# Optimization experiments

Measured on AMD Instinct MI355X. Metric: run time of the kernel, lower is better.

The kernel has to match this reference:

```python
"""Hybrid decoder trunk: DEPTH layers, each with one parallel-head-group token mixer followed by a convolutional gated MLP.

Each layer:
  h = RMSNorm(x)
  z = h @ W_in                      (single combined projection; columns partitioned between the two head groups)
  group A (GLA, 4 heads): chunked gated linear attention with a low-rank data-dependent forget gate,
          per-head RMSNorm and SiLU output gate
  group B (SWA, 8 query heads / 2 kv heads): sliding-window (128) grouped-query softmax attention with
          QK-norm, ALiBi distance penalty and learned per-head attention sinks, computed in banded 128-blocks
  x = x + concat([o_A, o_B]) @ W_out
  x = x + W_down( SiLU(a) * b ),  [a, b] = causal_depthwise_conv3( RMSNorm(x) @ W_up )

Inputs:  x (BATCH, SEQ, D_MODEL) float32 and per-layer parameters stacked on a leading DEPTH axis.
Output:  (BATCH, SEQ, D_MODEL).
"""
import math
import jax, jax.numpy as jnp
from jax import lax
import numpy as np

D_MODEL = 1024
BATCH = 4
SEQ = 8192
DEPTH = 2

D_MIX = D_MODEL
GLA_HEADS = 4
GLA_DV = D_MIX // 2 // GLA_HEADS
GLA_DK = GLA_DV // 2
GLA_LOWRANK = 16
GLA_TAU = 16.0
GLA_CHUNK = 64
SWA_HEADS = 8
SWA_KV_HEADS = 2
SWA_HD = (D_MIX - GLA_HEADS * GLA_DV) // SWA_HEADS
SWA_WINDOW = 128
D_FF = 2816
CONV_K = 3
EPS = 1e-6

GLA_Q = GLA_HEADS * GLA_DK
GLA_K = GLA_HEADS * GLA_DK
GLA_V = GLA_HEADS * GLA_DV
GLA_R = GLA_HEADS * GLA_DV
SWA_Q = SWA_HEADS * SWA_HD
SWA_K = SWA_KV_HEADS * SWA_HD
SWA_V = SWA_KV_HEADS * SWA_HD
SPLITS = (GLA_Q, GLA_K, GLA_V, GLA_R, GLA_LOWRANK, SWA_Q, SWA_K, SWA_V)
P_IN = sum(SPLITS)


def alibi_slopes(n_heads):
    return np.array([2.0 ** (-8.0 * (h + 1) / n_heads) for h in range(n_heads)], dtype=np.float32)


def rms_norm(x, g):
    xf = x.astype(jnp.float32)
    y = xf * lax.rsqrt(jnp.mean(xf * xf, axis=-1, keepdims=True) + EPS)
    return (y * g.astype(jnp.float32)).astype(x.dtype)


def split_cols(z, sizes):
    idx = np.cumsum(sizes)[:-1].tolist()
    return jnp.split(z, idx, axis=-1)


def gla_chunked(q, k, v, log_a):
    """Causal gated linear attention. q,k,log_a: (B,L,H,dk); v: (B,L,H,dv). Returns (B,L,H,dv) float32.
    S_t = diag(a_t) S_{t-1} + k_t^T v_t ;  o_t = q_t S_t."""
    B, L, H, dk = q.shape
    dv = v.shape[-1]
    C = GLA_CHUNK
    n = L // C

    def chunk(t):
        return t.astype(jnp.float32).reshape(B, n, C, H, t.shape[-1]).transpose(0, 3, 1, 2, 4)

    q, k, v, log_a = chunk(q), chunk(k), chunk(v), chunk(log_a)
    b = jnp.cumsum(log_a, axis=-2)
    b_last = b[..., -1:, :]
    qe = q * jnp.exp(b)
    ke = k * jnp.exp(-b)
    causal = jnp.tril(jnp.ones((C, C), dtype=bool))
    A = jnp.einsum('bhncd,bhnsd->bhncs', qe, ke)
    A = jnp.where(causal, A, 0.0)
    o_intra = jnp.einsum('bhncs,bhnsv->bhncv', A, v)
    kd = k * jnp.exp(b_last - b)
    chunk_state = jnp.einsum('bhncd,bhncv->bhndv', kd, v)
    decay = jnp.exp(b_last[..., 0, :])

    def step(S, inp):
        dec, cs = inp
        return S * dec[..., None] + cs, S

    S0 = jnp.zeros((B, H, dk, dv), jnp.float32)
    _, S_prev = lax.scan(step, S0, (jnp.moveaxis(decay, 2, 0), jnp.moveaxis(chunk_state, 2, 0)))
    S_prev = jnp.moveaxis(S_prev, 0, 2)
    o_inter = jnp.einsum('bhncd,bhndv->bhncv', qe, S_prev)
    o = o_intra + o_inter
    return o.transpose(0, 2, 3, 1, 4).reshape(B, L, H, dv)


def swa_sink_attention(q, k, v, sinks):
    """Causal sliding-window GQA with ALiBi and per-head sinks in banded blocks.
    q: (B,L,Hq,hd); k,v: (B,L,Hkv,hd); sinks: (Hq,). Returns (B,L,Hq*hd) float32."""
    B, L, Hq, hd = q.shape
    Hkv = k.shape[2]
    G = Hq // Hkv
    W = SWA_WINDOW
    nb = L // W
    qb = q.reshape(B, nb, W, Hkv, G, hd)
    kb = k.reshape(B, nb, W, Hkv, hd)
    vb = v.reshape(B, nb, W, Hkv, hd)
    pad = ((0, 0), (1, 0), (0, 0), (0, 0), (0, 0))
    kk = jnp.concatenate([jnp.pad(kb, pad)[:, :-1], kb], axis=2)
    vv = jnp.concatenate([jnp.pad(vb, pad)[:, :-1], vb], axis=2)
    s = jnp.einsum('bnqkgd,bnskd->bnkgqs', qb, kk,
                   preferred_element_type=jnp.float32) * (1.0 / math.sqrt(hd))
    i = jnp.arange(W)[:, None]
    j = jnp.arange(2 * W)[None, :]
    dist = (W + i - j).astype(jnp.float32)
    key_abs = (jnp.arange(nb)[:, None, None] - 1) * W + j[None]
    mask = (dist >= 0) & (dist < W) & (key_abs >= 0)
    slopes = jnp.asarray(alibi_slopes(Hq)).reshape(Hkv, G)
    s = s - slopes[:, :, None, None] * dist
    s = jnp.where(mask[None, :, None, None], s, -jnp.inf)
    sink = sinks.astype(jnp.float32).reshape(Hkv, G)[None, None, :, :, None, None]
    m = jnp.maximum(jnp.max(s, axis=-1, keepdims=True), sink)
    p = jnp.exp(s - m)
    denom = jnp.sum(p, axis=-1, keepdims=True) + jnp.exp(sink - m)
    p = p / denom
    o = jnp.einsum('bnkgqs,bnskd->bnqkgd', p, vv.astype(jnp.float32))
    return o.reshape(B, L, Hq * hd)


def causal_dwconv(u, w, b):
    K = w.shape[0]
    L = u.shape[1]
    up = jnp.pad(u, ((0, 0), (K - 1, 0), (0, 0)))
    out = up[:, 0:L] * w[0]
    for j in range(1, K):
        out = out + up[:, j:j + L] * w[j]
    return out + b


def hybrid_layer(x, mix_norm, w_in, w_alpha2, b_alpha, gla_norm, q_norm, k_norm, sinks,
                 w_out, ffn_norm, w_up, conv_w, conv_b, w_down):
    B, L, _ = x.shape
    dt = x.dtype
    h = rms_norm(x, mix_norm)
    z = h @ w_in
    gq, gk, gv, gr, glr, sq, sk, sv = split_cols(z, SPLITS)

    log_a = jax.nn.log_sigmoid((glr @ w_alpha2 + b_alpha).astype(jnp.float32)) / GLA_TAU
    gq = gq.reshape(B, L, GLA_HEADS, GLA_DK) * (GLA_DK ** -0.5)
    gk = gk.reshape(B, L, GLA_HEADS, GLA_DK)
    gv = gv.reshape(B, L, GLA_HEADS, GLA_DV)
    o_gla = gla_chunked(gq, gk, gv, log_a.reshape(B, L, GLA_HEADS, GLA_DK))
    o_gla = rms_norm(o_gla, gla_norm).reshape(B, L, GLA_V)
    o_gla = (o_gla * jax.nn.silu(gr.astype(jnp.float32))).astype(dt)

    sq = rms_norm(sq.reshape(B, L, SWA_HEADS, SWA_HD), q_norm)
    sk = rms_norm(sk.reshape(B, L, SWA_KV_HEADS, SWA_HD), k_norm)
    sv = sv.reshape(B, L, SWA_KV_HEADS, SWA_HD)
    o_swa = swa_sink_attention(sq, sk, sv, sinks).astype(dt)

    x = x + jnp.concatenate([o_gla, o_swa], axis=-1) @ w_out

    h2 = rms_norm(x, ffn_norm)
    u = causal_dwconv(h2 @ w_up, conv_w, conv_b)
    a, bval = jnp.split(u, 2, axis=-1)
    return x + (jax.nn.silu(a) * bval) @ w_down


def setup_inputs(seed: int = 0) -> dict:
    key = jax.random.key(seed)
    ks = jax.random.split(key, 16)
    f = jnp.float32

    def nrm(k, shape, scale):
        return jax.random.normal(k, shape, f) * scale

    return {
        "x": nrm(ks[0], (BATCH, SEQ, D_MODEL), 1.0),
        "mix_norm": 1.0 + nrm(ks[1], (DEPTH, D_MODEL), 0.02),
        "w_in": nrm(ks[2], (DEPTH, D_MODEL, P_IN), D_MODEL ** -0.5),
        "w_alpha2": nrm(ks[3], (DEPTH, GLA_LOWRANK, GLA_Q), GLA_LOWRANK ** -0.5),
        "b_alpha": nrm(ks[4], (DEPTH, GLA_Q), 0.1),
        "gla_norm": 1.0 + nrm(ks[5], (DEPTH, GLA_DV), 0.02),
        "q_norm": 1.0 + nrm(ks[6], (DEPTH, SWA_HD), 0.02),
        "k_norm": 1.0 + nrm(ks[7], (DEPTH, SWA_HD), 0.02),
        "sinks": nrm(ks[8], (DEPTH, SWA_HEADS), 0.5),
        "w_out": nrm(ks[9], (DEPTH, D_MIX, D_MODEL), (2.0 * D_MIX) ** -0.5),
        "ffn_norm": 1.0 + nrm(ks[10], (DEPTH, D_MODEL), 0.02),
        "w_up": nrm(ks[11], (DEPTH, D_MODEL, 2 * D_FF), D_MODEL ** -0.5),
        "conv_w": nrm(ks[12], (DEPTH, CONV_K, 2 * D_FF), CONV_K ** -0.5),
        "conv_b": nrm(ks[13], (DEPTH, 2 * D_FF), 0.02),
        "w_down": nrm(ks[14], (DEPTH, D_FF, D_MODEL), (2.0 * D_FF) ** -0.5),
    }


def reference(x, mix_norm, w_in, w_alpha2, b_alpha, gla_norm, q_norm, k_norm, sinks,
              w_out, ffn_norm, w_up, conv_w, conv_b, w_down):
    for l in range(DEPTH):
        x = hybrid_layer(x, mix_norm[l], w_in[l], w_alpha2[l], b_alpha[l], gla_norm[l],
                         q_norm[l], k_norm[l], sinks[l], w_out[l], ffn_norm[l], w_up[l],
                         conv_w[l], conv_b[l], w_down[l])
    return x
```

## Files before the change

kernel.hip:

```cpp
#include <hip/hip_runtime.h>
#include <hip/hip_cooperative_groups.h>
#include <cstdio>
#include <cstdint>
namespace cg = cooperative_groups;
namespace pg8 {
#define PG8_LAS __attribute__((address_space(3)))
typedef unsigned short bf16_t;
typedef short bf16x8 __attribute__((ext_vector_type(8)));
typedef float f32x4 __attribute__((ext_vector_type(4)));
typedef unsigned u32x4 __attribute__((ext_vector_type(4)));
constexpr int BM = 256, BK = 64, HALF = 128, HTB = HALF * BK * 2  , STAGE_BYTES = 8 * HTB, NXCD = 8, WGM = 8;

__host__ __device__ __forceinline__ int lds_byte(int r, int c) { const int st = (r >> 4) * 2 + (c >> 5), rr = r & 15, cc = c & 31, ob = rr * 64 + cc * 2; return st * 1024 + (ob ^ (((ob >> 9) & 1) << 5)); }
__host__ __device__ __forceinline__ void stage_rc(int b, int& R, int& C) { const int st = b / 1024, sb = b % 1024, swz = sb ^ (((sb >> 9) & 1) << 5); R = (st >> 1) * 16 + swz / 64; C = (st & 1) * 32 + (swz % 64) / 2; }
__host__ __device__ __forceinline__ int perm32(int rho) { const int n = rho >> 4, i = rho & 15; return 8 * (i >> 2) + 4 * n + (i & 3); }

struct Unit { int pm, pn, ui; };
struct Gemm { const bf16_t* A; const bf16_t* Bt; int M, N, K; };

struct StaticOrder {
    int nM, nN, nwg, G, c;
    __host__ __device__ void init(int M, int N, int G_, int c_) { nM = M / BM; nN = N / BM; nwg = nM * nN; G = G_; c = c_; }
    __host__ __device__ bool next(int i, Unit& u) const {
        const long L = (long)i * G + c; if (L >= nwg) return false;
// ... 460 lines not shown
#pragma unroll
          for (int i = 0; i < 8; ++i) { k0[i] = bflo(kraw[i]) * __expf(bl0 - (b0[i] + o0)); k1[i] = bfhi(kraw[i]) * __expf(bl1 - (b1[i] + o1)); }
          v4u w0, w1; w0.x = cvtpk(k0[0], k0[1]); w0.y = cvtpk(k0[2], k0[3]); w0.z = cvtpk(k0[4], k0[5]); w0.w = cvtpk(k0[6], k0[7]); w1.x = cvtpk(k1[0], k1[1]); w1.y = cvtpk(k1[2], k1[3]); w1.z = cvtpk(k1[4], k1[5]); w1.w = cvtpk(k1[6], k1[7]);
          *(LAS v4u*)(kdT + d0 * 72 + 8 * rg) = w0; *(LAS v4u*)(kdT + (d0 + 1) * 72 + 8 * rg) = w1; }
        if (rg == 0) *(f32x2_t*)(DEC + (size_t)unit * 64 + d0) = (f32x2_t){__expf(bl0), __expf(bl1)};
#pragma unroll
        for (int it = 0; it < 2; ++it) { const int id = t + 256 * it, rp = id >> 4, cg8 = id & 15;
            const v4u w0 = vw[2 * it], w1 = vw[2 * it + 1];
            LAS unsigned* vp = (LAS unsigned*)(vT + (8 * cg8) * 72 + 2 * rp);
            vp[0 * 36] = (w0.x & 0xffff) | (w1.x << 16); vp[1 * 36] = (w0.x >> 16) | (w1.x & 0xffff0000u); vp[2 * 36] = (w0.y & 0xffff) | (w1.y << 16); vp[3 * 36] = (w0.y >> 16) | (w1.y & 0xffff0000u);
            vp[4 * 36] = (w0.z & 0xffff) | (w1.z << 16); vp[5 * 36] = (w0.z >> 16) | (w1.z & 0xffff0000u); vp[6 * 36] = (w0.w & 0xffff) | (w1.w << 16); vp[7 * 36] = (w0.w >> 16) | (w1.w & 0xffff0000u); }
        LDSBAR();
        if (p + G < NUNIT / 2) GA_LOAD(p + G);
        {
            const int fr = t & 15, fq = (t >> 4) & 3;
            bf16x8 Xk[2];
#pragma unroll
            for (int ks = 0; ks < 2; ++ks) Xk[ks] = *(const LAS bf16x8*)(kdT + (16 * seg + fr) * 72 + 32 * ks + 8 * fq);
#pragma unroll
            for (int vb = 0; vb < 8; ++vb) { f32x4 acc = (f32x4){0.f, 0.f, 0.f, 0.f};
#pragma unroll
                for (int ks = 0; ks < 2; ++ks) acc = mfma16(Xk[ks], *(const LAS bf16x8*)(vT + (16 * vb + fr) * 72 + 32 * ks + 8 * fq), acc);
                v2u sw; sw.x = cvtpk(acc[0], acc[1]); sw.y = cvtpk(acc[2], acc[3]); *(v2u*)(ST + (size_t)unit * 8192 + (16 * vb + fr) * 64 + 16 * seg + 4 * fq) = sw; }
        }
        LDSBAR();
    }
#undef GA_LOAD
}

__device__ __forceinline__ void gla_scan_phase(const Args& a, int G) {
    unsigned char* const wsx = arg_ws();
    const unsigned* ST = (const unsigned*)(wsx + WS_ST); const float* DEC = (const float*)(wsx + WS_DEC); unsigned* SP = (unsigned*)(wsx + WS_SP);
    int tid_ = threadIdx.x; asm volatile("" : "+v"(tid_));
    if (tid_ >= 256) return;
    for (int e = blockIdx.x * 256 + tid_; e < 16 * 4096; e += G * 256) {
        const int bh = e >> 12, ep = e & 4095, d = (2 * ep) & 63; float S0 = 0.f, S1 = 0.f;
        const unsigned* stp = ST + (size_t)bh * NCHUNK * 4096 + ep; const float* dp = DEC + (size_t)bh * NCHUNK * 64 + d; unsigned* sp = SP + (size_t)bh * NCHUNK * 4096 + ep;
#pragma unroll 1
        for (int n0 = 0; n0 < NCHUNK; n0 += 32) {
            unsigned cs[32]; float d0[32], d1[32];
#pragma unroll
            for (int j = 0; j < 32; ++j) { cs[j] = stp[(size_t)(n0 + j) * 4096]; const f32x2_t dd = *(const f32x2_t*)(dp + (n0 + j) * 64); d0[j] = dd.x; d1[j] = dd.y; }
#pragma unroll
            for (int j = 0; j < 32; ++j) { sp[(size_t)(n0 + j) * 4096] = cvtpk(S0, S1); S0 = S0 * d0[j] + bflo(cs[j]); S1 = S1 * d1[j] + bfhi(cs[j]); }
        }
    }
}

__device__ __forceinline__ void gla_c_phase(const Args& a, int l, LAS unsigned char* lds, int G) {
    unsigned char* const wsx = arg_ws();
    int tid_ = threadIdx.x; asm volatile("" : "+v"(tid_)); const int tid = tid_, hw = tid >> 8, t = tid & 255, d = t & 63, seg = t >> 6, segs = __builtin_amdgcn_readfirstlane(seg);
    LAS unsigned char* base = lds + hw * 65536;
    LAS float* tot = (LAS float*)base; LAS bf16* qe = (LAS bf16*)(base + 1024); LAS bf16* ke = (LAS bf16*)(base + 10240); LAS bf16* vT = (LAS bf16*)(base + 19456);
    LAS float* Am = (LAS float*)(base + 37888); LAS float* rsum = (LAS float*)(base + 54528);
    const bf16* Z = (const bf16*)(wsx + WS_Z); const float* LA = (const float*)(wsx + WS_LA); const bf16* SP = (const bf16*)(wsx + WS_SP); bf16* OMIX = (bf16*)(wsx + WS_OMIX);
    const float* gnorm = arg_in(5) + l * 128;
    LAS float* gnl = (LAS float*)(lds + 131072);
    if (tid < 128) gnl[tid] = gnorm[tid];
    LDSBAR();
    const int dp = t & 31, rg = t >> 5, d0 = 2 * dp;
    LAS float* tot2 = (LAS float*)(base + 37888);
    f32x2_t lav[8]; unsigned qraw[8], kraw[8]; v4u vw[4];
#define GC_LOAD(pp) do { const int unit_ = 2 * (pp) + hw, n_ = unit_ & (NCHUNK - 1), bh_ = unit_ >> 7, h_ = bh_ & 3, b_ = bh_ >> 2, tok_ = b_ * SEQ + n_ * 64; \
        _Pragma("unroll") for (int i = 0; i < 8; ++i) { const size_t row_ = (size_t)(tok_ + 8 * rg + i); { const unsigned lw_ = *(const unsigned*)((const bf16*)LA + row_ * 256 + h_ * 64 + d0); lav[i] = (f32x2_t){bflo(lw_), bfhi(lw_)}; } qraw[i] = *(const unsigned*)(Z + row_ * ZLD + ZQ + h_ * 64 + d0); kraw[i] = *(const unsigned*)(Z + row_ * ZLD + ZK + h_ * 64 + d0); } \
        _Pragma("unroll") for (int it = 0; it < 4; ++it) { const int id = t + 256 * (it >> 1), row = 2 * (id >> 4) + (it & 1), cg8 = id & 15; vw[it] = *(const v4u*)(Z + (size_t)(tok_ + row) * ZLD + ZV + h_ * 128 + 8 * cg8); } } while (0)
    if ((int)blockIdx.x < NUNIT / 2) GC_LOAD((int)blockIdx.x);
    for (int p = blockIdx.x; p < NUNIT / 2; p += G) {
        const int unit = 2 * p + hw, n = unit & (NCHUNK - 1), bh = unit >> 7, h = bh & 3, b = bh >> 2;
        const int tok0 = b * SEQ + n * 64;
        bf16x8 Xs[8][2]; v2u grw[8];
        { const int fr = t & 15, fq = (t >> 4) & 3;
#pragma unroll
          for (int vb = 0; vb < 8; ++vb) {
#pragma unroll
              for (int ks = 0; ks < 2; ++ks) Xs[vb][ks] = *(const bf16x8*)(SP + (size_t)unit * 8192 + (32 * (vb >> 1) + 8 * (fr >> 2) + 4 * (vb & 1) + (fr & 3)) * 64 + 32 * ks + 8 * fq);
              grw[vb] = *(const v2u*)(Z + (size_t)(tok0 + 16 * seg + fr) * ZLD + ZR + h * 128 + 32 * (vb >> 1) + 8 * fq + 4 * (vb & 1)); } }
        float b0[8], b1[8]; float r0 = 0.f, r1 = 0.f;
#pragma unroll
        for (int i = 0; i < 8; ++i) { r0 += lav[i].x; b0[i] = r0; r1 += lav[i].y; b1[i] = r1; }
        *(LAS f32x2_t*)(tot2 + rg * 64 + d0) = (f32x2_t){r0, r1};
        LDSBAR();
        float o0 = 0.f, o1 = 0.f;
#pragma unroll
        for (int s = 0; s < 8; ++s) { const f32x2_t tv = *(const LAS f32x2_t*)(tot2 + s * 64 + d0); if (s < rg) { o0 += tv.x; o1 += tv.y; } }
#pragma unroll
        for (int i = 0; i < 8; ++i) { const int c = 8 * rg + i; const float bb0 = b0[i] + o0, bb1 = b1[i] + o1;
            *(LAS unsigned*)(qe + c * 72 + d0) = cvtpk(bflo(qraw[i]) * __expf(bb0), bfhi(qraw[i]) * __expf(bb1));
            *(LAS unsigned*)(ke + c * 72 + d0) = cvtpk(bflo(kraw[i]) * __expf(-bb0), bfhi(kraw[i]) * __expf(-bb1)); }
#pragma unroll
        for (int it = 0; it < 2; ++it) { const int id = t + 256 * it, rp = id >> 4, cg8 = id & 15;
            const v4u w0 = vw[2 * it], w1 = vw[2 * it + 1];
            LAS unsigned* vp = (LAS unsigned*)(vT + (8 * cg8) * 72 + 2 * rp);
            vp[0 * 36] = (w0.x & 0xffff) | (w1.x << 16); vp[1 * 36] = (w0.x >> 16) | (w1.x & 0xffff0000u); vp[2 * 36] = (w0.y & 0xffff) | (w1.y << 16); vp[3 * 36] = (w0.y >> 16) | (w1.y & 0xffff0000u);
            vp[4 * 36] = (w0.z & 0xffff) | (w1.z << 16); vp[5 * 36] = (w0.z >> 16) | (w1.z & 0xffff0000u); vp[6 * 36] = (w0.w & 0xffff) | (w1.w << 16); vp[7 * 36] = (w0.w >> 16) | (w1.w & 0xffff0000u); }
        LDSBAR();
        if (p + G < NUNIT / 2) GC_LOAD(p + G);
        {
            const int fr = t & 15, fq = (t >> 4) & 3;
            bf16x8 Yq[2];
#pragma unroll
            for (int ks = 0; ks < 2; ++ks) Yq[ks] = *(const LAS bf16x8*)(qe + (16 * seg + fr) * 72 + 32 * ks + 8 * fq);
            f32x4 sc[4];
#pragma unroll
            for (int sb = 0; sb < 4; ++sb) { sc[sb] = (f32x4){0.f, 0.f, 0.f, 0.f};
                if (sb <= segs) {
#pragma unroll
                    for (int ks = 0; ks < 2; ++ks) sc[sb] = mfma16(*(const LAS bf16x8*)(ke + (16 * sb + fr) * 72 + 32 * ks + 8 * fq), Yq[ks], sc[sb]);
                    if (sb == segs) {
#pragma unroll
                        for (int e = 0; e < 4; ++e) sc[sb][e] = (4 * fq + e <= fr) ? sc[sb][e] : 0.f; }
                } }
            f32x4 o[8];
#pragma unroll
            for (int vb = 0; vb < 8; ++vb) o[vb] = (f32x4){0.f, 0.f, 0.f, 0.f};
#pragma unroll
            for (int k2 = 0; k2 < 2; ++k2) {
                if (2 * k2 <= segs) {
                    const bf16x8 P = mk8(cvtpk(sc[2 * k2][0], sc[2 * k2][1]), cvtpk(sc[2 * k2][2], sc[2 * k2][3]), cvtpk(sc[2 * k2 + 1][0], sc[2 * k2 + 1][1]), cvtpk(sc[2 * k2 + 1][2], sc[2 * k2 + 1][3]));
#pragma unroll
                    for (int vb = 0; vb < 8; ++vb) { const LAS bf16* vp = vT + (32 * (vb >> 1) + 8 * (fr >> 2) + 4 * (vb & 1) + (fr & 3)) * 72 + 32 * k2 + 4 * fq;
                        const v2u lo = *(const LAS v2u*)vp, hi = *(const LAS v2u*)(vp + 16);
                        o[vb] = mfma16(mk8(lo.x, lo.y, hi.x, hi.y), P, o[vb]); }
                } }
#pragma unroll
            for (int ks = 0; ks < 2; ++ks)
#pragma unroll
                for (int vb = 0; vb < 8; ++vb) o[vb] = mfma16(Xs[vb][ks], Yq[ks], o[vb]);
            float ss = 0.f;
#pragma unroll
            for (int vb = 0; vb < 8; ++vb) ss += (o[vb][0] * o[vb][0] + o[vb][1] * o[vb][1]) + (o[vb][2] * o[vb][2] + o[vb][3] * o[vb][3]);
            ss += __shfl_xor(ss, 16); ss += __shfl_xor(ss, 32);
            const float r = rsqrtf(ss * (1.0f / 128.0f) + EPS);
            const size_t tok = (size_t)(tok0 + 16 * seg + fr);
#pragma unroll
            for (int vp2 = 0; vp2 < 4; ++vp2) { const int vc = 32 * vp2 + 8 * fq;
                const v2u g0 = grw[2 * vp2], g1 = grw[2 * vp2 + 1]; const f32x4 n0 = *(const LAS f32x4*)(gnl + vc), n1 = *(const LAS f32x4*)(gnl + vc + 4);
                const f32x4 oa = o[2 * vp2], ob = o[2 * vp2 + 1];
                v4u w; w.x = cvtpk(oa[0] * r * n0[0] * bflo(g0.x), oa[1] * r * n0[1] * bfhi(g0.x)); w.y = cvtpk(oa[2] * r * n0[2] * bflo(g0.y), oa[3] * r * n0[3] * bfhi(g0.y));
                w.z = cvtpk(ob[0] * r * n1[0] * bflo(g1.x), ob[1] * r * n1[1] * bfhi(g1.x)); w.w = cvtpk(ob[2] * r * n1[2] * bflo(g1.y), ob[3] * r * n1[3] * bfhi(g1.y));
                *(v4u*)(OMIX + tok * D + h * 128 + vc) = w; }
        }
        LDSBAR();
    }
#undef GC_LOAD
}

__device__ __forceinline__ void swa_phase(const Args& a, int l, LAS unsigned char* lds, int G) {
    unsigned char* const wsx = arg_ws();
    int tid_ = threadIdx.x; asm volatile("" : "+v"(tid_)); const int tid = tid_, lane = tid & 63, w = tid >> 6, fr0 = lane & 15, fq0 = lane >> 4;
    LAS bf16* Kn = (LAS bf16*)lds; LAS bf16* vT = (LAS bf16*)(lds + 36864);
    const bf16* Z = (const bf16*)(wsx + WS_Z); bf16* OMIX = (bf16*)(wsx + WS_OMIX);
    const float* qn = arg_in(6) + l * 64; const float* kn = arg_in(7) + l * 64; const float* sinks = arg_in(8) + l * 8;
    constexpr float LOG2E = 1.4426950408889634f;
    for (int unit = blockIdx.x; unit < NB * 64 * 2; unit += G) {
        const int kvh = unit & 1, nbk = (unit >> 1) & 63, b = unit >> 7;
        v4u qn0, qn1;
        { const size_t tq = (size_t)b * SEQ + nbk * 128 + 16 * w + fr0; qn0 = *(const v4u*)(Z + tq * ZLD + ZSQ + kvh * 256 + 8 * fq0); qn1 = *(const v4u*)(Z + tq * ZLD + ZSQ + kvh * 256 + 32 + 8 * fq0); }
#ifdef PROBE_SWA_STAGE
        for (int rep_ = 0; rep_ < 2; ++rep_) { if (rep_) LDSBAR();
#endif
        {
            const int j = tid >> 1, hf = tid & 1; int tok = b * SEQ + (nbk - 1) * 128 + j; if (tok < b * SEQ) tok = b * SEQ;
            const v4u* kp = (const v4u*)(Z + (size_t)tok * ZLD + ZSK + kvh * 64 + hf * 32);
            const int jp = tid >> 2, qd = tid & 3; int tv = b * SEQ + (nbk - 1) * 128 + 2 * jp; if (tv < b * SEQ) tv = b * SEQ;
            const v4u* vp0 = (const v4u*)(Z + (size_t)tv * ZLD + ZSV + kvh * 64 + qd * 16); const v4u* vp1 = (const v4u*)(Z + (size_t)(tv + 1) * ZLD + ZSV + kvh * 64 + qd * 16);
            v4u kw[4], va[2], vb[2];
#pragma unroll
            for (int c = 0; c < 4; ++c) kw[c] = kp[c];
            va[0] = vp0[0]; va[1] = vp0[1]; vb[0] = vp1[0]; vb[1] = vp1[1];
            float ss = 0.f;
#pragma unroll
            for (int c = 0; c < 4; ++c) { const float e0 = bflo(kw[c].x), e1 = bfhi(kw[c].x), e2 = bflo(kw[c].y), e3 = bfhi(kw[c].y), e4 = bflo(kw[c].z), e5 = bfhi(kw[c].z), e6 = bflo(kw[c].w), e7 = bfhi(kw[c].w);
                ss += ((e0 * e0 + e1 * e1) + (e2 * e2 + e3 * e3)) + ((e4 * e4 + e5 * e5) + (e6 * e6 + e7 * e7)); }
            ss += __shfl_xor(ss, 1);
            const float r = rsqrtf(ss * (1.0f / 64.0f) + EPS);
#pragma unroll
            for (int c = 0; c < 4; ++c) { const f32x4 g0 = *(const f32x4*)(kn + hf * 32 + 8 * c), g1 = *(const f32x4*)(kn + hf * 32 + 8 * c + 4);
                v4u o; o.x = cvtpk(bflo(kw[c].x) * r * g0[0], bfhi(kw[c].x) * r * g0[1]); o.y = cvtpk(bflo(kw[c].y) * r * g0[2], bfhi(kw[c].y) * r * g0[3]);
                o.z = cvtpk(bflo(kw[c].z) * r * g1[0], bfhi(kw[c].z) * r * g1[1]); o.w = cvtpk(bflo(kw[c].w) * r * g1[2], bfhi(kw[c].w) * r * g1[3]);
                *(LAS v4u*)(Kn + j * 72 + hf * 32 + 8 * c) = o; }
#pragma unroll
            for (int c = 0; c < 2; ++c) { LAS unsigned* vs = (LAS unsigned*)(vT + (qd * 16 + 8 * c) * 264 + 2 * jp); const v4u w0 = va[c], w1 = vb[c];
                vs[0 * 132] = (w0.x & 0xffff) | (w1.x << 16); vs[1 * 132] = (w0.x >> 16) | (w1.x & 0xffff0000u); vs[2 * 132] = (w0.y & 0xffff) | (w1.y << 16); vs[3 * 132] = (w0.y >> 16) | (w1.y & 0xffff0000u);
                vs[4 * 132] = (w0.z & 0xffff) | (w1.z << 16); vs[5 * 132] = (w0.z >> 16) | (w1.z & 0xffff0000u); vs[6 * 132] = (w0.w & 0xffff) | (w1.w << 16); vs[7 * 132] = (w0.w >> 16) | (w1.w & 0xffff0000u); }
        }
#ifdef PROBE_SWA_STAGE
        }
#endif
        LDSBAR();
        const f32x4 qg00 = *(const f32x4*)(qn + 8 * fq0), qg01 = *(const f32x4*)(qn + 8 * fq0 + 4), qg10 = *(const f32x4*)(qn + 32 + 8 * fq0), qg11 = *(const f32x4*)(qn + 32 + 8 * fq0 + 4);
        const f32x4 snk4 = *(const f32x4*)(sinks + kvh * 4);
        bf16x8 Kf[9][2];
#pragma unroll
        for (int sb = 0; sb < 9; ++sb)
#pragma unroll
            for (int ks = 0; ks < 2; ++ks) Kf[sb][ks] = *(const LAS bf16x8*)(Kn + (16 * (w + sb) + fr0) * 72 + 32 * ks + 8 * fq0);
#ifdef PROBE_SWA_HEADS
#pragma unroll 1
        for (int g8 = 0; g8 < 8; ++g8) { const int g = g8 & 3; if (g8 == 4) { const size_t tq = (size_t)b * SEQ + nbk * 128 + 16 * w + fr0; qn0 = *(const v4u*)(Z + tq * ZLD + ZSQ + kvh * 256 + 8 * fq0); qn1 = *(const v4u*)(Z + tq * ZLD + ZSQ + kvh * 256 + 32 + 8 * fq0); }
#else
#pragma unroll 2
        for (int g = 0; g < 4; ++g) {
#endif
            int fr = fr0, fq = fq0; asm volatile("" : "+v"(fr), "+v"(fq));
            const int qh = kvh * 4 + g; const size_t tok = (size_t)b * SEQ + nbk * 128 + 16 * w + fr;
            bf16x8 Yq[2];
            {   const v4u q0 = qn0, q1 = qn1;
                if (g < 3) { qn0 = *(const v4u*)(Z + tok * ZLD + ZSQ + (qh + 1) * 64 + 8 * fq); qn1 = *(const v4u*)(Z + tok * ZLD + ZSQ + (qh + 1) * 64 + 32 + 8 * fq); }
                float qf[16] = {bflo(q0.x), bfhi(q0.x), bflo(q0.y), bfhi(q0.y), bflo(q0.z), bfhi(q0.z), bflo(q0.w), bfhi(q0.w), bflo(q1.x), bfhi(q1.x), bflo(q1.y), bfhi(q1.y), bflo(q1.z), bfhi(q1.z), bflo(q1.w), bfhi(q1.w)};
                float ss = 0.f;
#pragma unroll
                for (int c = 0; c < 16; ++c) ss += qf[c] * qf[c];
                ss += __shfl_xor(ss, 16); ss += __shfl_xor(ss, 32);
                const float r = rsqrtf(ss * (1.0f / 64.0f) + EPS) * (0.125f * LOG2E);
#pragma unroll
                for (int ks = 0; ks < 2; ++ks) { const f32x4 g0 = ks ? qg10 : qg00, g1 = ks ? qg11 : qg01; const float* qq = qf + 8 * ks;
                    Yq[ks] = mk8(cvtpk(qq[0] * r * g0[0], qq[1] * r * g0[1]), cvtpk(qq[2] * r * g0[2], qq[3] * r * g0[3]), cvtpk(qq[4] * r * g1[0], qq[5] * r * g1[1]), cvtpk(qq[6] * r * g1[2], qq[7] * r * g1[3])); }
            }
            f32x4 sc[9];
#pragma unroll
            for (int sb = 0; sb < 9; ++sb) { sc[sb] = (f32x4){0.f, 0.f, 0.f, 0.f};
#pragma unroll
                for (int ks = 0; ks < 2; ++ks) sc[sb] = mfma16(Kf[sb][ks], Yq[ks], sc[sb]); }
            const float slope2 = exp2f(-(float)(qh + 1)) * LOG2E, sink2 = (g == 0 ? snk4[0] : g == 1 ? snk4[1] : g == 2 ? snk4[2] : snk4[3]) * LOG2E;
            const float nb = -slope2 * (float)(128 + fr - 4 * fq);
            const int dq = fr - 4 * fq;
            float mx = sink2;
#pragma unroll
            for (int sb = 0; sb < 9; ++sb) { const bool blk = !(nbk == 0 && w + sb < 8);
#pragma unroll
                for (int e = 0; e < 4; ++e) { const bool ok = blk && (sb == 0 ? (e > dq) : (sb == 8 ? (e <= dq) : true));
                    const float v = ok ? sc[sb][e] + (nb + slope2 * (float)(16 * sb + e)) : -INFINITY; sc[sb][e] = v; mx = fmaxf(mx, v); } }
            mx = fmaxf(mx, __shfl_xor(mx, 16)); mx = fmaxf(mx, __shfl_xor(mx, 32));
            float ls = 0.f;
#pragma unroll
            for (int sb = 0; sb < 9; ++sb)
#pragma unroll
                for (int e = 0; e < 4; ++e) { const float p = __builtin_amdgcn_exp2f(sc[sb][e] - mx); sc[sb][e] = p; ls += p; }
            ls += __shfl_xor(ls, 16); ls += __shfl_xor(ls, 32);
            ls += __builtin_amdgcn_exp2f(sink2 - mx);
            f32x4 o[4];
#pragma unroll
            for (int db = 0; db < 4; ++db) o[db] = (f32x4){0.f, 0.f, 0.f, 0.f};
#pragma unroll
            for (int k2 = 0; k2 < 5; ++k2) {
                const bf16x8 P = (k2 < 4) ? mk8(cvtpk(sc[2 * k2][0], sc[2 * k2][1]), cvtpk(sc[2 * k2][2], sc[2 * k2][3]), cvtpk(sc[(2 * k2 + 1) % 9][0], sc[(2 * k2 + 1) % 9][1]), cvtpk(sc[(2 * k2 + 1) % 9][2], sc[(2 * k2 + 1) % 9][3]))
                                          : mk8(cvtpk(sc[8][0], sc[8][1]), cvtpk(sc[8][2], sc[8][3]), 0u, 0u);
#pragma unroll
                for (int db = 0; db < 4; ++db) { const LAS bf16* vp = vT + (32 * (db >> 1) + 8 * (fr >> 2) + 4 * (db & 1) + (fr & 3)) * 264 + 16 * (w + 2 * k2) + 4 * fq;
                    const v2u lo = *(const LAS v2u*)vp, hi = (k2 < 4) ? *(const LAS v2u*)(vp + 16) : lo;
                    o[db] = mfma16(mk8(lo.x, lo.y, hi.x, hi.y), P, o[db]); }
            }
            const float inv = 1.0f / ls;
#pragma unroll
            for (int kk = 0; kk < 2; ++kk) { v4u wv; wv.x = cvtpk(o[2 * kk][0] * inv, o[2 * kk][1] * inv); wv.y = cvtpk(o[2 * kk][2] * inv, o[2 * kk][3] * inv); wv.z = cvtpk(o[2 * kk + 1][0] * inv, o[2 * kk + 1][1] * inv); wv.w = cvtpk(o[2 * kk + 1][2] * inv, o[2 * kk + 1][3] * inv);
                *(v4u*)(OMIX + tok * D + 512 + qh * 64 + 32 * kk + 8 * fq) = wv; }
        }
        LDSBAR();
    }
}

__device__ __forceinline__ void fixup_units(const pg8::StaticOrder& S) {
    unsigned char* const wsx = arg_ws();
    const float* HP = (const float*)(wsx + WS_HP); const float* HC = (const float*)(wsx + WS_HC); bf16* ACT = (bf16*)(wsx + WS_ACT);
    int tid_ = threadIdx.x; asm volatile("" : "+v"(tid_));
    pg8::Unit u;
    for (int i = 0; S.next(i, u); ++i) {
        const int pm = u.pm;
        if ((pm & 31) == 0) continue;
        for (int idx = tid_; idx < 2 * FF; idx += 512) {
            const int j = idx % FF, r = idx / FF;
            const int pn = j >> 7, jj = j & 127, ia = 256 * pn + jj, ib = ia + 128;
            const float* hp = HP + ((size_t)pm * 2 + r) * FF2; const float* hc = HC + ((size_t)(pm - 1) * 2 + (1 - r)) * FF2;
            const float ua = hp[ia] + hc[ia], ub = hp[ib] + hc[ib];
            ACT[(((size_t)pm * (FF / 64) + (j >> 6)) * 256 + r) * 64 + (j & 63)] = (bf16)f2bf(silu_f(ua) * ub);
        }
    }
    asm volatile("s_waitcnt vmcnt(0)" ::: "memory");
    __syncthreads();
}

#define XB_TMO      128
#define XB_XCNT(j)  (256  + 64 * (j))
#define XB_XSUB(j)  (1280 + 64 * (j))
#define XB_XGEN(j)  (2304 + 64 * (j))
#define XB_TOP      3328
#define XB_TOPGEN   3392
#define XCD_BAR_WORDS 3456
#define XB_SPIN_CAP (1u << 18)

__device__ __forceinline__ unsigned xb_ld(unsigned* p)              { return __hip_atomic_load(p, __ATOMIC_RELAXED, __HIP_MEMORY_SCOPE_AGENT); }
__device__ __forceinline__ unsigned xb_add(unsigned* p, unsigned v) { return __hip_atomic_fetch_add(p, v, __ATOMIC_RELAXED, __HIP_MEMORY_SCOPE_AGENT); }
__device__ __forceinline__ unsigned xb_xcc_id() { return (unsigned)__builtin_amdgcn_s_getreg((3 << 11) | 20) & 0xFu; }
#define XB_SPIN(cond, bar) do { unsigned _sp = 0; while (cond) { __builtin_amdgcn_s_sleep(1); \
    if ((++_sp & 255u) == 0u) { if (xb_ld(&(bar)[XB_TMO])) break; if (_sp > XB_SPIN_CAP) { atomicAdd(&(bar)[XB_TMO], 1u); break; } } } } while (0)

struct XcdBarrier {
    unsigned* bar; unsigned x;
    volatile LAS unsigned* st;
};

__device__ __forceinline__ XcdBarrier xcd_barrier_post(unsigned* bar, volatile LAS unsigned* st) {
    XcdBarrier b; b.bar = bar; b.x = xb_xcc_id(); b.st = st;
    if (threadIdx.x == 0) (void)xb_add(&bar[XB_XCNT(b.x)], 1u);
    return b;
}
__device__ __forceinline__ void xcd_barrier_complete(unsigned* bar, unsigned x, unsigned& nloc, unsigned& nx) {
    const unsigned G = gridDim.x * gridDim.y * gridDim.z;
    unsigned sum, cnt, mine, sp = 0u;
    for (;;) {
        sum = 0u; cnt = 0u; mine = 0u;
#pragma unroll
        for (unsigned j = 0; j < 16; ++j) { const unsigned c = xb_ld(&bar[XB_XCNT(j)]); sum += c; cnt += (c > 0u) ? 1u : 0u; mine = (j == x) ? c : mine; }
        if (sum == G) break;
        __builtin_amdgcn_s_sleep(1);
        if ((++sp & 255u) == 0u) { if (xb_ld(&bar[XB_TMO])) break; if (sp > XB_SPIN_CAP) { atomicAdd(&bar[XB_TMO], 1u); break; } }
    }
    nloc = mine > 0u ? mine : 1u; nx = cnt > 0u ? cnt : 1u;
}

__device__ __forceinline__ void xcd_barrier(const XcdBarrier& b) {
    asm volatile("s_waitcnt vmcnt(0)" ::: "memory");
    __syncthreads();
    if (threadIdx.x == 0) {
        unsigned* bar = b.bar;
        __builtin_amdgcn_s_waitcnt(0);
        unsigned nloc = b.st[0], nx = b.st[1];
        const unsigned old = xb_add(&bar[XB_XSUB(b.x)], 1u);
        const unsigned gen = old / nloc;
        if (old + 1u == (gen + 1u) * nloc) {
            __builtin_amdgcn_fence(__ATOMIC_RELEASE, "agent");
            asm volatile("s_waitcnt vmcnt(0)" ::: "memory");
            const unsigned og = xb_add(&bar[XB_TOP], 1u);
            const unsigned tg = og / nx;
            if (og + 1u == (tg + 1u) * nx) xb_add(&bar[XB_TOPGEN], 1u);
            else XB_SPIN(xb_ld(&bar[XB_TOPGEN]) == tg, bar);
            __builtin_amdgcn_fence(__ATOMIC_ACQUIRE, "agent");
            xb_add(&bar[XB_XGEN(b.x)], 1u);
            asm volatile("s_waitcnt vmcnt(0)" ::: "memory");
        } else {
            XB_SPIN(xb_ld(&bar[XB_XGEN(b.x)]) == gen, bar);
            __builtin_amdgcn_fence(__ATOMIC_ACQUIRE, "agent");
            asm volatile("s_waitcnt vmcnt(0)" ::: "memory");
        }
    }
    __syncthreads();
}

__device__ __forceinline__ void rstd_prefill(const pg8::StaticOrder& S, const float* ssq, LAS float* Rall) {
    int tid = threadIdx.x; asm volatile("" : "+v"(tid));
    pg8::Unit u;
    if (tid < 256) for (int i = 0; S.next(i, u); ++i) Rall[i * 256 + tid] = pg8::row_rstd16(ssq, u.pm * 256 + tid);
    __syncthreads();
}
#ifndef REP_G1
#define REP_G1 1
#endif
#ifndef REP_G6
#define REP_G6 1
#endif
#ifndef REP_P0
#define REP_P0 1
#endif
#ifndef REP_GA
#define REP_GA 1
#endif
#ifndef REP_SWA
#define REP_SWA 1
#endif
#ifndef REP_GB
#define REP_GB 1
#endif
#ifndef REP_GC
#define REP_GC 1
#endif
#ifndef REP_FIX
#define REP_FIX 1
#endif
__global__ void __launch_bounds__(512, 2) hymba_fwd(Args a) {
    extern __shared__ __attribute__((aligned(16))) unsigned char lds_raw[];
    LAS unsigned char* lds = (LAS unsigned char*)lds_raw;
    cg::grid_group grid = cg::this_grid();
    const int G = gridDim.x;
    unsigned char* ws = arg_ws();
    volatile LAS unsigned* bst = (volatile LAS unsigned*)(lds + XOFF + 8192 + 1024);
    if (threadIdx.x < 2) bst[threadIdx.x] = 0u;
    __syncthreads();
    const XcdBarrier bar = xcd_barrier_post((unsigned*)(ws + WS_CTL), bst);
#define GSYNC() do { XcdBarrier b2_ = bar; asm volatile("" : "+s"(b2_.x)); xcd_barrier(b2_); } while (0)
#ifndef SK_P0
    for (int rep = 0; rep < REP_P0; ++rep) p0_prologue(a, lds, G);
#endif
    if (threadIdx.x == 0) { unsigned nloc, nx; xcd_barrier_complete(bar.bar, bar.x, nloc, nx); bst[0] = nloc; bst[1] = nx; }
    __syncthreads();
    if (G == 0x7fffffff) grid.sync();
    GSYNC();
    for (int l = 0; l < DEPTH; ++l) {
#ifndef SK_G1
        {
            unsigned char* const ws = arg_ws();
            pg8::Gemm g{(const pg8::bf16_t*)(ws + WS_XB), (const pg8::bf16_t*)(ws + WS_WIN) + (size_t)l * N_IN * D, T, N_IN, D};
            pg8::StaticOrder S; S.init(T, N_IN, G, (int)blockIdx.x);
            rstd_prefill(S, (const float*)(ws + WS_SSQ), (LAS float*)(lds + RALL_OFF));
            pg8::EpiIn E{(pg8::bf16_t*)(ws + WS_Z), (float*)(ws + WS_LA), (const float*)(ws + WS_SSQ), arg_in(4) + l * 256, (LAS float*)(lds + RALL_OFF), 0};
#ifdef PROBE_G1_NOSTORE
            { pg8::EpiIn E2 = E; E2.nostore = (G > 0); pg8::gemm_phase<pg8::EpiIn, pg8::StaticOrder, true, true, D>(lds, g, S, E2); }
#endif
            for (int rep = 0; rep < REP_G1; ++rep) pg8::gemm_phase<pg8::EpiIn, pg8::StaticOrder, true, true, D>(lds, g, S, E);
        }
#endif
        GSYNC();
#ifndef SK_GA
// ... 82 lines not shown
```

Baseline: 1.930 ms.

## Prefetch next SWA unit's K/V/Q into registers and re-read K fragments from LDS

The sliding-window attention phase now issues the global loads of K, V and the first Q head for the next work unit right after the LDS barrier. Those loads overlap with the current unit's score and softmax compute instead of stalling at the start of each iteration. To make room for the extra prefetch registers, the 18 cached K fragments are dropped and read from LDS inside each head's MFMA loop. This trades register pressure for more LDS reads per head.

```diff
diff --git a/kernel.hip b/kernel.hip
--- a/kernel.hip
+++ b/kernel.hip
@@ -636,22 +636,24 @@
     const bf16* Z = (const bf16*)(wsx + WS_Z); bf16* OMIX = (bf16*)(wsx + WS_OMIX);
     const float* qn = arg_in(6) + l * 64; const float* kn = arg_in(7) + l * 64; const float* sinks = arg_in(8) + l * 8;
     constexpr float LOG2E = 1.4426950408889634f;
+    v4u kw[4], va[2], vb[2], qnx0, qnx1;
+#define SWA_LOAD(uu) do { const int kvh_ = (uu) & 1, nbk_ = ((uu) >> 1) & 63, b_ = (uu) >> 7; \
+        { const int j_ = tid >> 1, hf_ = tid & 1; int tok_ = b_ * SEQ + (nbk_ - 1) * 128 + j_; if (tok_ < b_ * SEQ) tok_ = b_ * SEQ; \
+          const v4u* kp_ = (const v4u*)(Z + (size_t)tok_ * ZLD + ZSK + kvh_ * 64 + hf_ * 32); \
+          const int jp_ = tid >> 2, qd_ = tid & 3; int tv_ = b_ * SEQ + (nbk_ - 1) * 128 + 2 * jp_; if (tv_ < b_ * SEQ) tv_ = b_ * SEQ; \
+          const v4u* vp0_ = (const v4u*)(Z + (size_t)tv_ * ZLD + ZSV + kvh_ * 64 + qd_ * 16); const v4u* vp1_ = (const v4u*)(Z + (size_t)(tv_ + 1) * ZLD + ZSV + kvh_ * 64 + qd_ * 16); \
+          _Pragma("unroll") for (int c = 0; c < 4; ++c) kw[c] = kp_[c]; \
+          va[0] = vp0_[0]; va[1] = vp0_[1]; vb[0] = vp1_[0]; vb[1] = vp1_[1]; } \
+        { const size_t tq_ = (size_t)b_ * SEQ + nbk_ * 128 + 16 * w + fr0; qnx0 = *(const v4u*)(Z + tq_ * ZLD + ZSQ + kvh_ * 256 + 8 * fq0); qnx1 = *(const v4u*)(Z + tq_ * ZLD + ZSQ + kvh_ * 256 + 32 + 8 * fq0); } } while (0)
+    if ((int)blockIdx.x < NB * 64 * 2) SWA_LOAD((int)blockIdx.x);
     for (int unit = blockIdx.x; unit < NB * 64 * 2; unit += G) {
         const int kvh = unit & 1, nbk = (unit >> 1) & 63, b = unit >> 7;
-        v4u qn0, qn1;
-        { const size_t tq = (size_t)b * SEQ + nbk * 128 + 16 * w + fr0; qn0 = *(const v4u*)(Z + tq * ZLD + ZSQ + kvh * 256 + 8 * fq0); qn1 = *(const v4u*)(Z + tq * ZLD + ZSQ + kvh * 256 + 32 + 8 * fq0); }
+        v4u qn0 = qnx0, qn1 = qnx1;
 #ifdef PROBE_SWA_STAGE
         for (int rep_ = 0; rep_ < 2; ++rep_) { if (rep_) LDSBAR();
 #endif
         {
-            const int j = tid >> 1, hf = tid & 1; int tok = b * SEQ + (nbk - 1) * 128 + j; if (tok < b * SEQ) tok = b * SEQ;
-            const v4u* kp = (const v4u*)(Z + (size_t)tok * ZLD + ZSK + kvh * 64 + hf * 32);
-            const int jp = tid >> 2, qd = tid & 3; int tv = b * SEQ + (nbk - 1) * 128 + 2 * jp; if (tv < b * SEQ) tv = b * SEQ;
-            const v4u* vp0 = (const v4u*)(Z + (size_t)tv * ZLD + ZSV + kvh * 64 + qd * 16); const v4u* vp1 = (const v4u*)(Z + (size_t)(tv + 1) * ZLD + ZSV + kvh * 64 + qd * 16);
-            v4u kw[4], va[2], vb[2];
-#pragma unroll
-            for (int c = 0; c < 4; ++c) kw[c] = kp[c];
-            va[0] = vp0[0]; va[1] = vp0[1]; vb[0] = vp1[0]; vb[1] = vp1[1];
+            const int j = tid >> 1, hf = tid & 1, jp = tid >> 2, qd = tid & 3;
             float ss = 0.f;
 #pragma unroll
             for (int c = 0; c < 4; ++c) { const float e0 = bflo(kw[c].x), e1 = bfhi(kw[c].x), e2 = bflo(kw[c].y), e3 = bfhi(kw[c].y), e4 = bflo(kw[c].z), e5 = bfhi(kw[c].z), e6 = bflo(kw[c].w), e7 = bfhi(kw[c].w);
@@ -672,13 +674,9 @@
         }
 #endif
         LDSBAR();
+        if (unit + G < NB * 64 * 2) SWA_LOAD(unit + G);
         const f32x4 qg00 = *(const f32x4*)(qn + 8 * fq0), qg01 = *(const f32x4*)(qn + 8 * fq0 + 4), qg10 = *(const f32x4*)(qn + 32 + 8 * fq0), qg11 = *(const f32x4*)(qn + 32 + 8 * fq0 + 4);
         const f32x4 snk4 = *(const f32x4*)(sinks + kvh * 4);
-        bf16x8 Kf[9][2];
-#pragma unroll
-        for (int sb = 0; sb < 9; ++sb)
-#pragma unroll
-            for (int ks = 0; ks < 2; ++ks) Kf[sb][ks] = *(const LAS bf16x8*)(Kn + (16 * (w + sb) + fr0) * 72 + 32 * ks + 8 * fq0);
 #ifdef PROBE_SWA_HEADS
 #pragma unroll 1
         for (int g8 = 0; g8 < 8; ++g8) { const int g = g8 & 3; if (g8 == 4) { const size_t tq = (size_t)b * SEQ + nbk * 128 + 16 * w + fr0; qn0 = *(const v4u*)(Z + tq * ZLD + ZSQ + kvh * 256 + 8 * fq0); qn1 = *(const v4u*)(Z + tq * ZLD + ZSQ + kvh * 256 + 32 + 8 * fq0); }
@@ -705,7 +703,7 @@
 #pragma unroll
             for (int sb = 0; sb < 9; ++sb) { sc[sb] = (f32x4){0.f, 0.f, 0.f, 0.f};
 #pragma unroll
-                for (int ks = 0; ks < 2; ++ks) sc[sb] = mfma16(Kf[sb][ks], Yq[ks], sc[sb]); }
+                for (int ks = 0; ks < 2; ++ks) sc[sb] = mfma16(*(const LAS bf16x8*)(Kn + (16 * (w + sb) + fr) * 72 + 32 * ks + 8 * fq), Yq[ks], sc[sb]); }
             const float slope2 = exp2f(-(float)(qh + 1)) * LOG2E, sink2 = (g == 0 ? snk4[0] : g == 1 ? snk4[1] : g == 2 ? snk4[2] : snk4[3]) * LOG2E;
             const float nb = -slope2 * (float)(128 + fr - 4 * fq);
             const int dq = fr - 4 * fq;
@@ -742,6 +740,7 @@
         }
         LDSBAR();
     }
+#undef SWA_LOAD
 }
 
 __device__ __forceinline__ void fixup_units(const pg8::StaticOrder& S) {
```

After: 1.915 ms. Within noise of the previous version (-0.8%).
